# Kernel tuning notes

Hardware: AMD Instinct MI355X
Metric: run time of the kernel (lower is better)

## Reference

```python
"""Hybrid decoder trunk with parallel head groups (Hymba-style) mixing a causal
Conformer convolution module and stick-breaking attention.

Inputs:
  x : (BATCH, SEQ, D_MODEL) float32 residual stream
  p : (DEPTH, BATCH, SEQ, PLE_DIM) float32 per-layer input embeddings
  plus stacked per-layer parameters (leading axis DEPTH) and a final norm gain.
Output:
  (BATCH, SEQ, D_MODEL) float32

Per layer i:
  hn = RMSNorm(h)
  u  = hn @ W_in[i]  -> columns split into
       attention group: q, k, v, gate   (ATTN_DIM each, N_HEADS x HEAD_DIM)
       conv group     : glu_value, glu_gate, gate (CONV_DIM each)
  attention: stick-breaking, strictly causal, no positional encoding,
       swept in 128-query blocks; per-head RMSNorm; * silu(gate)
  conv: GLU -> causal depthwise conv (width 31) -> LayerNorm over channels ->
       swish -> pointwise projection; RMSNorm; * silu(gate)
  h = h + concat(attn, conv) @ W_out[i]
  h = h + (p[i] @ W_ple[i]) * sigmoid(RMSNorm(h) @ W_ple_gate[i])
Final RMSNorm.
"""
import jax, jax.numpy as jnp
from jax import lax
import numpy as np

D_MODEL = 1024
BATCH = 8
SEQ = 2048
DEPTH = 2

D_MIX = D_MODEL
ATTN_DIM = D_MIX // 2
CONV_DIM = D_MIX - ATTN_DIM
HEAD_DIM = 64
N_HEADS = ATTN_DIM // HEAD_DIM
CONV_WIDTH = 31
Q_BLOCK = 128
PLE_DIM = 256
D_IN = 4 * ATTN_DIM + 3 * CONV_DIM
EPS = 1e-6


def rms_norm(x, g):
    xf = x.astype(jnp.float32)
    y = xf * lax.rsqrt(jnp.mean(xf * xf, axis=-1, keepdims=True) + EPS)
    return (y * g.astype(jnp.float32)).astype(x.dtype)


def layer_norm(x, g, b):
    xf = x.astype(jnp.float32)
    mu = jnp.mean(xf, axis=-1, keepdims=True)
    xc = xf - mu
    y = xc * lax.rsqrt(jnp.mean(xc * xc, axis=-1, keepdims=True) + EPS)
    return (y * g.astype(jnp.float32) + b.astype(jnp.float32)).astype(x.dtype)


def stick_breaking_attention(q, k, v):
    """q, k, v: (B, S, H, Dh). Strictly causal stick-breaking attention.
    A[t,s] = sigmoid(z_ts) * prod_{s<j<t} (1 - sigmoid(z_tj)), s < t, computed in
    log space with a reverse cumulative sum of log(1 - beta) terms."""
    S = q.shape[1]
    scale = HEAD_DIM ** -0.5
    outs = []
    for blk in range(S // Q_BLOCK):
        q0 = blk * Q_BLOCK
        kend = q0 + Q_BLOCK
        qb = q[:, q0:kend]
        kb = k[:, :kend]
        vb = v[:, :kend]
        z = jnp.einsum('bqhd,bkhd->bhqk', qb, kb).astype(jnp.float32) * scale
        qpos = q0 + jnp.arange(Q_BLOCK)[:, None]
        kpos = jnp.arange(kend)[None, :]
        causal = kpos < qpos
        log_1m_beta = jnp.where(causal, -jax.nn.softplus(z), 0.0)
        suffix = lax.cumsum(log_1m_beta, axis=3, reverse=True) - log_1m_beta
        log_a = jax.nn.log_sigmoid(z) + suffix
        a = jnp.where(causal, jnp.exp(log_a), 0.0)
        outs.append(jnp.einsum('bhqk,bkhd->bqhd', a.astype(v.dtype), vb))
    return jnp.concatenate(outs, axis=1)


def causal_depthwise_conv(x, w, b):
    """x: (B, S, C); w: (CONV_WIDTH, C); b: (C,). Left-padded so out[t] uses x[<=t]."""
    rhs = w[:, None, :].astype(x.dtype)
    y = lax.conv_general_dilated(
        x, rhs, window_strides=(1,), padding=((CONV_WIDTH - 1, 0),),
        dimension_numbers=('NWC', 'WIO', 'NWC'), feature_group_count=x.shape[-1])
    return y + b.astype(x.dtype)


def setup_inputs(seed: int = 0) -> dict:
    key = jax.random.key(seed)
    ks = jax.random.split(key, 16)
    f32 = jnp.float32
    nrm = lambda k, shape, s: jax.random.normal(k, shape, f32) * s
    return {
        "x": nrm(ks[0], (BATCH, SEQ, D_MODEL), 1.0),
        "p": nrm(ks[1], (DEPTH, BATCH, SEQ, PLE_DIM), 1.0),
        "norm_g": 1.0 + nrm(ks[2], (DEPTH, D_MODEL), 0.02),
        "w_in": nrm(ks[3], (DEPTH, D_MODEL, D_IN), D_MODEL ** -0.5),
        "attn_out_g": 1.0 + nrm(ks[4], (DEPTH, HEAD_DIM), 0.02),
        "dw_w": nrm(ks[5], (DEPTH, CONV_WIDTH, CONV_DIM), CONV_WIDTH ** -0.5),
        "dw_b": nrm(ks[6], (DEPTH, CONV_DIM), 0.02),
        "conv_ln_g": 1.0 + nrm(ks[7], (DEPTH, CONV_DIM), 0.02),
        "conv_ln_b": nrm(ks[8], (DEPTH, CONV_DIM), 0.02),
        "w_pw": nrm(ks[9], (DEPTH, CONV_DIM, CONV_DIM), CONV_DIM ** -0.5),
        "conv_out_g": 1.0 + nrm(ks[10], (DEPTH, CONV_DIM), 0.02),
        "w_out": nrm(ks[11], (DEPTH, D_MIX, D_MODEL), D_MIX ** -0.5),
        "ple_norm_g": 1.0 + nrm(ks[12], (DEPTH, D_MODEL), 0.02),
        "w_ple_gate": nrm(ks[13], (DEPTH, D_MODEL, D_MODEL), D_MODEL ** -0.5),
        "w_ple": nrm(ks[14], (DEPTH, PLE_DIM, D_MODEL), PLE_DIM ** -0.5),
        "final_g": 1.0 + nrm(ks[15], (D_MODEL,), 0.02),
    }


def reference(x, p, norm_g, w_in, attn_out_g, dw_w, dw_b, conv_ln_g, conv_ln_b,
              w_pw, conv_out_g, w_out, ple_norm_g, w_ple_gate, w_ple, final_g):
    B, S, _ = x.shape
    split_at = np.cumsum([ATTN_DIM, ATTN_DIM, ATTN_DIM, ATTN_DIM,
                          CONV_DIM, CONV_DIM])
    h = x
    for i in range(DEPTH):
        hn = rms_norm(h, norm_g[i])
        u = hn @ w_in[i]
        q, k, v, g_attn, c_val, c_gate, g_conv = jnp.split(u, split_at, axis=-1)

        heads = lambda t: t.reshape(B, S, N_HEADS, HEAD_DIM)
        o = stick_breaking_attention(heads(q), heads(k), heads(v))
        o = rms_norm(o, attn_out_g[i]).reshape(B, S, ATTN_DIM)
        y_attn = o * jax.nn.silu(g_attn)

        c = c_val * jax.nn.sigmoid(c_gate)
        c = causal_depthwise_conv(c, dw_w[i], dw_b[i])
        c = jax.nn.silu(layer_norm(c, conv_ln_g[i], conv_ln_b[i]))
        c = c @ w_pw[i]
        y_conv = rms_norm(c, conv_out_g[i]) * jax.nn.silu(g_conv)

        y = jnp.concatenate([y_attn, y_conv], axis=-1) @ w_out[i]
        h = h + y

        gate = jax.nn.sigmoid(rms_norm(h, ple_norm_g[i]) @ w_ple_gate[i])
        h = h + (p[i].astype(h.dtype) @ w_ple[i]) * gate
    return rms_norm(h, final_g)
```

## Files before the change

kernel.hip:

```cpp
#include <hip/hip_runtime.h>
#include <hip/hip_cooperative_groups.h>
#include <cstdio>
#include <cstdint>
namespace cg = cooperative_groups;
namespace pg8 {
#define PG8_LAS __attribute__((address_space(3)))
typedef unsigned short bf16_t;
typedef short bf16x8 __attribute__((ext_vector_type(8)));
typedef float f32x4 __attribute__((ext_vector_type(4)));
typedef unsigned u32x4 __attribute__((ext_vector_type(4)));
constexpr int BM = 256, BK = 64, HALF = 128, HTB = HALF * BK * 2  , STAGE_BYTES = 8 * HTB, NXCD = 8, WGM = 8;

__host__ __device__ __forceinline__ int lds_byte(int r, int c) { const int st = (r >> 4) * 2 + (c >> 5), rr = r & 15, cc = c & 31, ob = rr * 64 + cc * 2; return st * 1024 + (ob ^ (((ob >> 9) & 1) << 5)); }
__host__ __device__ __forceinline__ void stage_rc(int b, int& R, int& C) { const int st = b / 1024, sb = b % 1024, swz = sb ^ (((sb >> 9) & 1) << 5); R = (st >> 1) * 16 + swz / 64; C = (st & 1) * 32 + (swz % 64) / 2; }
__host__ __device__ __forceinline__ int perm32(int rho) { const int n = rho >> 4, i = rho & 15; return 8 * (i >> 2) + 4 * n + (i & 3); }

struct Unit { int pm, pn; };
struct Gemm { const bf16_t* A; const bf16_t* Bt; int M, N, K; };

struct StaticOrder {
    int nM, nN, nwg, G, c;
    __host__ __device__ void init(int M, int N, int G_, int c_) { nM = M / BM; nN = N / BM; nwg = nM * nN; G = G_; c = c_; }
    __host__ __device__ bool next(int i, Unit& u) const {
        const long L = (long)i * G + c; if (L >= nwg) return false;
// ... 29 lines not shown
#define PG8_WAIT_V(n) asm volatile("s_waitcnt vmcnt(" #n ")" ::: "memory")
#define PG8_WAIT_L(n) asm volatile("s_waitcnt lgkmcnt(" #n ")" ::: "memory")
#define PG8_BAR __builtin_amdgcn_s_barrier()
#define PG8_SCHED __builtin_amdgcn_sched_barrier(0)
    Unit cur, nxt; int ui = 0;
    if (!S.next(0, cur)) return;
    f32x4 acc[2][2][4][2];
#pragma unroll
    for (int a = 0; a < 2; ++a)
#pragma unroll
        for (int b = 0; b < 2; ++b)
#pragma unroll
            for (int m = 0; m < 4; ++m)
#pragma unroll
                for (int n = 0; n < 2; ++n) acc[a][b][m][n] = (f32x4){0.f, 0.f, 0.f, 0.f};
    bf16x8 At[4][2], B0[2][2], B1[2][2];
    const char* cA = (const char*)g.A + (size_t)cur.pm * tstep; const char* cB = (const char*)g.Bt + (size_t)cur.pn * tstep;
    S.a_ready(cur);
    if constexpr (SP2) {
        PG8_STAGE(PG8_SB(0, 0), cB, voffB); PG8_STAGE(PG8_SB(0, 1), cB + hstep, voffB); PG8_STAGE(PG8_SA(0, 0), cA, voffA); PG8_STAGE(PG8_SA(0, 1), cA + hstep, voffA);
        if (wr == 1) PG8_BAR;
        PG8_WAIT_V(2); PG8_BAR;
        PG8_STAGE(PG8_SB(1, 0), cB + kstep, voffB); PG8_STAGE(PG8_SA(1, 0), cA + kstep, voffA); PG8_STAGE(PG8_SB(1, 1), cB + hstep + kstep, voffB);
        PG8_WAIT_V(6); PG8_BAR;
    } else {
        PG8_STAGE(PG8_SB(0, 0), cB, voffB); PG8_STAGE(PG8_SA(0, 0), cA, voffA); PG8_STAGE(PG8_SB(0, 1), cB + hstep, voffB); PG8_STAGE(PG8_SA(0, 1), cA + hstep, voffA);
        if (wr == 1) PG8_BAR;
        PG8_WAIT_V(4); PG8_BAR;
        PG8_STAGE(PG8_SB(1, 0), cB + kstep, voffB); PG8_STAGE(PG8_SA(1, 0), cA + kstep, voffA); PG8_STAGE(PG8_SB(1, 1), cB + hstep + kstep, voffB);
        PG8_WAIT_V(6); PG8_BAR;
    }
    for (;;) {
        const bool has_next = S.next(ui + 1, nxt);
        const char* nA = has_next ? (const char*)g.A + (size_t)nxt.pm * tstep : cA; const char* nB = has_next ? (const char*)g.Bt + (size_t)nxt.pn * tstep : cB;
        for (int t = 0; t < nt; t += 2) {
            if constexpr (Epi::MID_T > 0) { if (t == Epi::MID_T) E.mid(acc, cur); }
            const bool last = (t == nt - 2);
            const char* a1 = cA + (size_t)(t + 1) * kstep;
            const char* a2 = last ? nA : cA + (size_t)(t + 2) * kstep; const char* b2 = last ? nB : cB + (size_t)(t + 2) * kstep;
            const char* a3 = a2 + kstep; const char* b3 = b2 + kstep;
            if (last && has_next) S.a_ready(nxt);
            if constexpr (SP2) {
            PG8_LDB(B0, 0, 0); PG8_LDB(B1, 0, 1); PG8_SCHED; PG8_LDA(At, 0, 0); PG8_STAGE(PG8_SA(1, 1), a1 + hstep, voffA);
            PG8_WAIT_V(8); PG8_WAIT_L(0); PG8_BAR; PG8_MMA(0, 0, At, B0); PG8_MMA(0, 1, At, B1); PG8_BAR; PG8_SCHED;
            PG8_LDA(At, 0, 1); PG8_STAGE(PG8_SB(0, 0), b2, voffB); PG8_STAGE(PG8_SB(0, 1), b2 + hstep, voffB); PG8_STAGE(PG8_SA(0, 0), a2, voffA);
            PG8_WAIT_V(8); PG8_WAIT_L(0); PG8_BAR; PG8_MMA(1, 0, At, B0); PG8_MMA(1, 1, At, B1); PG8_BAR; PG8_SCHED;
            PG8_LDB(B0, 1, 0); PG8_LDB(B1, 1, 1); PG8_SCHED; PG8_LDA(At, 1, 0); PG8_STAGE(PG8_SA(0, 1), a2 + hstep, voffA);
            PG8_WAIT_V(8); PG8_WAIT_L(0); PG8_BAR; PG8_MMA(0, 0, At, B0); PG8_MMA(0, 1, At, B1); PG8_BAR; PG8_SCHED;
            PG8_LDA(At, 1, 1); PG8_STAGE(PG8_SB(1, 0), b3, voffB); PG8_STAGE(PG8_SB(1, 1), b3 + hstep, voffB); PG8_STAGE(PG8_SA(1, 0), a3, voffA);
            PG8_WAIT_V(8); PG8_WAIT_L(0); PG8_BAR; PG8_MMA(1, 0, At, B0); PG8_MMA(1, 1, At, B1); PG8_BAR; PG8_SCHED;
            } else {
            PG8_LDB(B0, 0, 0); PG8_SCHED; PG8_LDA(At, 0, 0); PG8_STAGE(PG8_SA(1, 1), a1 + hstep, voffA);
            PG8_WAIT_L(8); PG8_BAR; PG8_WAIT_L(0); PG8_MMA(0, 0, At, B0); PG8_BAR; PG8_SCHED;
            PG8_LDB(B1, 0, 1); PG8_STAGE(PG8_SB(0, 0), b2, voffB);
            PG8_BAR; PG8_WAIT_L(0); PG8_MMA(0, 1, At, B1); PG8_BAR;
            PG8_LDA(At, 0, 1); PG8_STAGE(PG8_SA(0, 0), a2, voffA);
            PG8_BAR; PG8_WAIT_L(0); PG8_MMA(1, 0, At, B0); PG8_BAR; PG8_SCHED;
            PG8_STAGE(PG8_SB(0, 1), b2 + hstep, voffB);
            PG8_WAIT_V(6); PG8_BAR; PG8_MMA(1, 1, At, B1); PG8_BAR;
            PG8_LDB(B0, 1, 0); PG8_SCHED; PG8_LDA(At, 1, 0); PG8_STAGE(PG8_SA(0, 1), a2 + hstep, voffA);
            PG8_WAIT_L(8); PG8_BAR; PG8_WAIT_L(0); PG8_MMA(0, 0, At, B0); PG8_BAR; PG8_SCHED;
            PG8_LDB(B1, 1, 1); PG8_STAGE(PG8_SB(1, 0), b3, voffB);
            PG8_BAR; PG8_WAIT_L(0); PG8_MMA(0, 1, At, B1); PG8_BAR;
            PG8_LDA(At, 1, 1); PG8_STAGE(PG8_SA(1, 0), a3, voffA);
            PG8_BAR; PG8_WAIT_L(0); PG8_MMA(1, 0, At, B0); PG8_BAR; PG8_SCHED;
            PG8_STAGE(PG8_SB(1, 1), b3 + hstep, voffB);
            PG8_WAIT_V(6); PG8_BAR; PG8_MMA(1, 1, At, B1); PG8_BAR;
            }
        }
        if constexpr (ALIGN_EPI) { if (wr == 0) PG8_BAR; }
        if constexpr (!Epi::AFTER_DRAIN) { E(acc, cur, wr, wc, fr, fq); S.done(cur); }
        if (!has_next) break;
#pragma unroll
        for (int a = 0; a < 2; ++a)
#pragma unroll
            for (int b = 0; b < 2; ++b)
#pragma unroll
                for (int m = 0; m < 4; ++m)
#pragma unroll
                    for (int n = 0; n < 2; ++n) acc[a][b][m][n] = (f32x4){0.f, 0.f, 0.f, 0.f};
        cur = nxt; cA = nA; cB = nB; ++ui;
        if constexpr (ALIGN_EPI) { if (wr == 1) PG8_BAR; }
    }
    PG8_WAIT_V(0);
    if constexpr (!ALIGN_EPI) { if (wr == 0) PG8_BAR; }
    PG8_BAR;
    if constexpr (Epi::AFTER_DRAIN) { E.fused(acc, cur, wr, wc, fr, fq, lds, wid, lane); S.done(cur); }
#undef PG8_SA
#undef PG8_SB
#undef PG8_STAGE
#undef PG8_LDA
#undef PG8_LDB
#undef PG8_MMA
#undef PG8_WAIT_V
#undef PG8_WAIT_L
#undef PG8_BAR
#undef PG8_SCHED
}
}

#define LAS __attribute__((address_space(3)))
typedef unsigned short bf16_t;
typedef short bf16x8 __attribute__((ext_vector_type(8)));
typedef float f32x4 __attribute__((ext_vector_type(4)));
typedef float f32x2 __attribute__((ext_vector_type(2)));
typedef float f32x16 __attribute__((ext_vector_type(16)));
typedef unsigned u32x4 __attribute__((ext_vector_type(4)));
typedef unsigned u32x2 __attribute__((ext_vector_type(2)));
typedef __bf16 bf16x2_t __attribute__((ext_vector_type(2)));

constexpr int NB = 8, SEQ = 2048, DM = 1024, MT = NB * SEQ, DIN = 3584, NH = 8, HD = 64, CWID = 31, PLE = 256, CD = 512;
constexpr float EPS = 1e-6f;
constexpr float QSCALE = 0.125f * 1.4426950408889634f;

constexpr size_t MiB = 1u << 20;
constexpr size_t W_IN = 0, W_PW = 7340032, W_OUT = W_PW + 524288, W_PG = W_OUT + 2097152, W_PLE = W_PG + 2097152, W_LAYER = 12 * MiB;
static_assert(W_PLE + 524288 == W_LAYER, "weight map");
constexpr int UP = 2560, UQ = 0, UK = 512, USGA = 1024, UGLU = 1536, USGC = 2048;
constexpr size_t WS_PB = 24 * MiB, WS_HB = 40 * MiB, WS_Y = 72 * MiB, WS_VT = 104 * MiB, WS_SSA = 120 * MiB, WS_SSB = 121 * MiB, WS_SSC = 122 * MiB, WS_U = 123 * MiB;
constexpr size_t WS_H1B = WS_U  , WS_C2 = 203 * MiB, WS_EB = 219 * MiB, WS_CTL = 252 * MiB, CTL_BYTES = 16384, WS_END = WS_CTL + CTL_BYTES;
static_assert(WS_U + (size_t)MT * UP * 2 <= WS_C2, "ws map");
constexpr int LDS_BYTES = 147456;
constexpr int NPHASE = 12;
#ifndef PROBE_DUP
#define PROBE_DUP 0
#endif

__device__ __forceinline__ unsigned pk2(float lo, float hi) { f32x2 v = {lo, hi}; bf16x2_t b = __builtin_convertvector(v, bf16x2_t); return __builtin_bit_cast(unsigned, b); }
__device__ __forceinline__ float bflo(unsigned u) { return __builtin_bit_cast(float, u << 16); }
__device__ __forceinline__ float bfhi(unsigned u) { return __builtin_bit_cast(float, u & 0xffff0000u); }
__device__ __forceinline__ float fexp2(float x) { return __builtin_amdgcn_exp2f(x); }
__device__ __forceinline__ float flog2(float x) { return __builtin_amdgcn_logf(x); }
__device__ __forceinline__ float frcp(float x) { return __builtin_amdgcn_rcpf(x); }
__device__ __forceinline__ float frsq(float x) { return __builtin_amdgcn_rsqf(x); }
__device__ __forceinline__ float sigmoidf_(float x) { return frcp(1.0f + fexp2(-1.4426950408889634f * x)); }
__device__ __forceinline__ float siluf_(float x) { return x * sigmoidf_(x); }
#define MFMA32(a, b, c) __builtin_amdgcn_mfma_f32_32x32x16_bf16((a), (b), (c), 0, 0, 0)

__device__ __forceinline__ float shx(float v, int m, int lane) { return __builtin_bit_cast(float, __builtin_amdgcn_ds_bpermute((lane ^ m) << 2, __builtin_bit_cast(int, v))); }
__device__ __forceinline__ float wave_sum(float v, int lane) {
#pragma unroll
    for (int o = 1; o < 64; o <<= 1) v += shx(v, o, lane);
    return v;
}
__device__ __forceinline__ float row_rstd(const float* ss, int row, int fq, int lane) {
    const f32x4 p = *(const f32x4*)(ss + (size_t)row * 16 + fq * 4);
    float s = (p[0] + p[1]) + (p[2] + p[3]);
    s += shx(s, 16, lane); s += shx(s, 32, lane);
    return frsq(s * (1.0f / DM) + EPS);
}

struct EpiIn {
    static constexpr bool PERM = true, AFTER_DRAIN = false; static constexpr int MID_T = 0;
    bf16_t* U; bf16_t* VT; const float* ss;
    __device__ __forceinline__ void operator()(const f32x4 (&acc)[2][2][4][2], const pg8::Unit& u, int, int, int, int) const {
        int t_ = threadIdx.x; asm volatile("" : "+v"(t_));
        const int lane = t_ & 63, fr = lane & 15, fq = lane >> 4, wid_ = __builtin_amdgcn_readfirstlane(t_ >> 6), wr = wid_ >> 2, wc = wid_ & 3;
        const int pn = u.pn;
        f32x4 pp[2][4];
#pragma unroll
        for (int ai = 0; ai < 2; ++ai)
#pragma unroll
            for (int m = 0; m < 4; ++m) pp[ai][m] = *(const f32x4*)(ss + (size_t)(u.pm * 256 + ai * 128 + wr * 64 + m * 16 + fr) * 16 + fq * 4);
#pragma unroll
        for (int ai = 0; ai < 2; ++ai)
#pragma unroll
            for (int m = 0; m < 4; ++m) {
                const int row = u.pm * 256 + ai * 128 + wr * 64 + m * 16 + fr;
                float s_ = (pp[ai][m][0] + pp[ai][m][1]) + (pp[ai][m][2] + pp[ai][m][3]);
                s_ += shx(s_, 16, lane); s_ += shx(s_, 32, lane);
                const float rs = frsq(s_ * (1.0f / DM) + EPS);
#pragma unroll
                for (int bj = 0; bj < 2; ++bj) {
                    const int col0 = pn * 256 + bj * 128 + wc * 32 + 8 * fq;
                    f32x4 v0 = acc[ai][bj][m][0] * rs, v1 = acc[ai][bj][m][1] * rs;
                    if (pn < 4) {
                        const float sc = pn < 2 ? QSCALE : 1.0f;
                        v0 = v0 * sc; v1 = v1 * sc;
                        u32x4 w; w[0] = pk2(v0[0], v0[1]); w[1] = pk2(v0[2], v0[3]); w[2] = pk2(v1[0], v1[1]); w[3] = pk2(v1[2], v1[3]);
                        *(u32x4*)(U + (size_t)row * UP + col0) = w;
                    } else if (pn < 6) {
                        const int vc = col0 - 1024, hh = vc >> 6, d0 = vc & 63, b = row >> 11, s = row & 2047;
                        bf16_t* vp = VT + ((size_t)((b * NH + hh) * HD + d0)) * SEQ + s;
                        const unsigned w0 = pk2(v0[0], v0[1]), w1 = pk2(v0[2], v0[3]), w2 = pk2(v1[0], v1[1]), w3 = pk2(v1[2], v1[3]);
                        vp[0 * SEQ] = (bf16_t)(w0 & 0xffffu); vp[1 * SEQ] = (bf16_t)(w0 >> 16);
                        vp[2 * SEQ] = (bf16_t)(w1 & 0xffffu); vp[3 * SEQ] = (bf16_t)(w1 >> 16);
                        vp[4 * SEQ] = (bf16_t)(w2 & 0xffffu); vp[5 * SEQ] = (bf16_t)(w2 >> 16);
                        vp[6 * SEQ] = (bf16_t)(w3 & 0xffffu); vp[7 * SEQ] = (bf16_t)(w3 >> 16);
                    } else if (pn < 8 || pn >= 12) {
                        u32x4 w; w[0] = pk2(siluf_(v0[0]), siluf_(v0[1])); w[1] = pk2(siluf_(v0[2]), siluf_(v0[3]));
                        w[2] = pk2(siluf_(v1[0]), siluf_(v1[1])); w[3] = pk2(siluf_(v1[2]), siluf_(v1[3]));
                        *(u32x4*)(U + (size_t)row * UP + (pn < 8 ? col0 - 512 : col0 - 1024)) = w;
                    } else {
                        const int ch0 = (col0 - 2048) >> 1;
                        u32x2 w; w[0] = pk2(v0[0] * sigmoidf_(v0[1]), v0[2] * sigmoidf_(v0[3])); w[1] = pk2(v1[0] * sigmoidf_(v1[1]), v1[2] * sigmoidf_(v1[3]));
                        *(u32x2*)(U + (size_t)row * UP + UGLU + ch0) = w;
                    }
                }
                asm volatile("" ::: "memory");
            }
    }
};

struct EpiPw {
    static constexpr bool PERM = true, AFTER_DRAIN = false; static constexpr int MID_T = 0;
    const bf16_t* U; bf16_t* Y; const float* cog; float* ssC;
    __device__ __forceinline__ void operator()(const f32x4 (&acc)[2][2][4][2], const pg8::Unit& u, int, int, int, int) const {
        int t_ = threadIdx.x; asm volatile("" : "+v"(t_));
        const int lane = t_ & 63, fr = lane & 15, fq = lane >> 4, wid_ = __builtin_amdgcn_readfirstlane(t_ >> 6), wr = wid_ >> 2, wc = wid_ & 3;
#pragma unroll
        for (int ai = 0; ai < 2; ++ai)
#pragma unroll
            for (int m = 0; m < 4; ++m) {
                const int row = u.pm * 256 + ai * 128 + wr * 64 + m * 16 + fr;
                float sq = 0.f;
#pragma unroll
                for (int bj = 0; bj < 2; ++bj) {
                    const int col0 = u.pn * 256 + bj * 128 + wc * 32 + 8 * fq;
                    const f32x4 v0 = acc[ai][bj][m][0], v1 = acc[ai][bj][m][1];
                    sq += (v0[0] * v0[0] + v0[1] * v0[1]) + (v0[2] * v0[2] + v0[3] * v0[3]) + (v1[0] * v1[0] + v1[1] * v1[1]) + (v1[2] * v1[2] + v1[3] * v1[3]);
                    const f32x4 g0 = *(const f32x4*)(cog + col0), g1 = *(const f32x4*)(cog + col0 + 4);
                    const u32x4 sg = *(const u32x4*)(U + (size_t)row * UP + USGC + col0);
                    u32x4 w;
                    w[0] = pk2(v0[0] * g0[0] * bflo(sg[0]), v0[1] * g0[1] * bfhi(sg[0])); w[1] = pk2(v0[2] * g0[2] * bflo(sg[1]), v0[3] * g0[3] * bfhi(sg[1]));
                    w[2] = pk2(v1[0] * g1[0] * bflo(sg[2]), v1[1] * g1[1] * bfhi(sg[2])); w[3] = pk2(v1[2] * g1[2] * bflo(sg[3]), v1[3] * g1[3] * bfhi(sg[3]));
                    *(u32x4*)(Y + (size_t)row * DM + col0) = w;
                }
                sq += shx(sq, 16, lane); sq += shx(sq, 32, lane);
                if (fq == 0) ssC[(size_t)row * 8 + u.pn * 4 + wc] = sq;
                asm volatile("" ::: "memory");
            }
    }
};

struct EpiE {
    static constexpr bool PERM = true, AFTER_DRAIN = false; static constexpr int MID_T = 0;
    bf16_t* EB;
    __device__ __forceinline__ void operator()(const f32x4 (&acc)[2][2][4][2], const pg8::Unit& u, int, int, int, int) const {
        int t_ = threadIdx.x; asm volatile("" : "+v"(t_));
        const int lane = t_ & 63, fr = lane & 15, fq = lane >> 4, wid_ = __builtin_amdgcn_readfirstlane(t_ >> 6), wr = wid_ >> 2, wc = wid_ & 3;
#pragma unroll
        for (int ai = 0; ai < 2; ++ai)
#pragma unroll
            for (int m = 0; m < 4; ++m) {
                const int row = u.pm * 256 + ai * 128 + wr * 64 + m * 16 + fr;
#pragma unroll
                for (int bj = 0; bj < 2; ++bj) {
                    const int col0 = u.pn * 256 + bj * 128 + wc * 32 + 8 * fq;
                    const f32x4 v0 = acc[ai][bj][m][0], v1 = acc[ai][bj][m][1];
                    u32x4 w; w[0] = pk2(v0[0], v0[1]); w[1] = pk2(v0[2], v0[3]); w[2] = pk2(v1[0], v1[1]); w[3] = pk2(v1[2], v1[3]);
                    *(u32x4*)(EB + (size_t)row * DM + col0) = w;
                }
                asm volatile("" ::: "memory");
            }
    }
};

template <bool BB> struct EpiOut {
    static constexpr bool PERM = true, AFTER_DRAIN = false; static constexpr int MID_T = 8;
    const float* base; const bf16_t* baseb; bf16_t* HB; float* ss; const float* ssC;
    __device__ __forceinline__ void mid(f32x4 (&acc)[2][2][4][2], const pg8::Unit& u) const {
        int t_ = threadIdx.x; asm volatile("" : "+v"(t_));
        const int lane = t_ & 63, fr = lane & 15, fq = lane >> 4, wid_ = __builtin_amdgcn_readfirstlane(t_ >> 6), wr = wid_ >> 2;
        f32x2 pc[2][4];
#pragma unroll
        for (int ai = 0; ai < 2; ++ai)
#pragma unroll
            for (int m = 0; m < 4; ++m) pc[ai][m] = *(const f32x2*)(ssC + (size_t)(u.pm * 256 + ai * 128 + wr * 64 + m * 16 + fr) * 8 + fq * 2);
#pragma unroll
        for (int ai = 0; ai < 2; ++ai)
#pragma unroll
            for (int m = 0; m < 4; ++m) {
                const f32x2 p = pc[ai][m];
                float s = p[0] + p[1];
                s += shx(s, 16, lane); s += shx(s, 32, lane);
                const float rs = frsq(s * (1.0f / CD) + EPS);
#pragma unroll
                for (int bj = 0; bj < 2; ++bj)
#pragma unroll
                    for (int n = 0; n < 2; ++n) acc[ai][bj][m][n] = acc[ai][bj][m][n] * rs;
            }
    }
    __device__ __forceinline__ void operator()(const f32x4 (&acc)[2][2][4][2], const pg8::Unit& u, int, int, int, int) const {
        int t_ = threadIdx.x; asm volatile("" : "+v"(t_));
        const int lane = t_ & 63, fr = lane & 15, fq = lane >> 4, wid_ = __builtin_amdgcn_readfirstlane(t_ >> 6), wr = wid_ >> 2, wc = wid_ & 3;
#pragma unroll
        for (int ai = 0; ai < 2; ++ai)
#pragma unroll
            for (int mp = 0; mp < 2; ++mp) {
                f32x4 bs[2][2][2];
#pragma unroll
                for (int mm = 0; mm < 2; ++mm)
#pragma unroll
                    for (int bj = 0; bj < 2; ++bj) {
                        const size_t off = (size_t)(u.pm * 256 + ai * 128 + wr * 64 + (2 * mp + mm) * 16 + fr) * DM + u.pn * 256 + bj * 128 + wc * 32 + 8 * fq;
                        if constexpr (BB) { const u32x4 r1 = *(const u32x4*)(baseb + off); f32x4 t0 = {bflo(r1[0]), bfhi(r1[0]), bflo(r1[1]), bfhi(r1[1])}, t1 = {bflo(r1[2]), bfhi(r1[2]), bflo(r1[3]), bfhi(r1[3])}; bs[mm][bj][0] = t0; bs[mm][bj][1] = t1; }
                        else { bs[mm][bj][0] = *(const f32x4*)(base + off); bs[mm][bj][1] = *(const f32x4*)(base + off + 4); }
                    }
#pragma unroll
                for (int mm = 0; mm < 2; ++mm) {
                    const int m = 2 * mp + mm;
                    const int row = u.pm * 256 + ai * 128 + wr * 64 + m * 16 + fr;
                    float sq = 0.f;
#pragma unroll
                    for (int bj = 0; bj < 2; ++bj) {
                        const size_t off = (size_t)row * DM + u.pn * 256 + bj * 128 + wc * 32 + 8 * fq;
                        const f32x4 h0 = bs[mm][bj][0] + acc[ai][bj][m][0], h1 = bs[mm][bj][1] + acc[ai][bj][m][1];
                        u32x4 w; w[0] = pk2(h0[0], h0[1]); w[1] = pk2(h0[2], h0[3]); w[2] = pk2(h1[0], h1[1]); w[3] = pk2(h1[2], h1[3]);
                        *(u32x4*)(HB + off) = w;
                        sq += (h0[0] * h0[0] + h0[1] * h0[1]) + (h0[2] * h0[2] + h0[3] * h0[3]) + (h1[0] * h1[0] + h1[1] * h1[1]) + (h1[2] * h1[2] + h1[3] * h1[3]);
                    }
// ... 281 lines not shown
            bf16_t* cp = C2 + (size_t)(r0 + tl) * CD + lane * 4;
            *(u32x2*)cp = wa; *(u32x2*)(cp + 256) = wb;
        }
    }
}

#define XB_TMO      128
#define XB_XCNT(j)  (256  + 64 * (j))
#define XB_XSUB(j)  (1280 + 64 * (j))
#define XB_XGEN(j)  (2304 + 64 * (j))
#define XB_TOP      3328
#define XB_TOPGEN   3392
#define XCD_BAR_WORDS 3456
#define XB_SPIN_CAP (1u << 18)

__device__ __forceinline__ unsigned xb_ld(unsigned* p)              { return __hip_atomic_load(p, __ATOMIC_RELAXED, __HIP_MEMORY_SCOPE_AGENT); }
__device__ __forceinline__ unsigned xb_add(unsigned* p, unsigned v) { return __hip_atomic_fetch_add(p, v, __ATOMIC_RELAXED, __HIP_MEMORY_SCOPE_AGENT); }
__device__ __forceinline__ unsigned xb_xcc_id() { return (unsigned)__builtin_amdgcn_s_getreg((3 << 11) | 20) & 0xFu; }
#define XB_SPIN(cond, bar) do { unsigned _sp = 0; while (cond) { __builtin_amdgcn_s_sleep(1); \
    if ((++_sp & 255u) == 0u) { if (xb_ld(&(bar)[XB_TMO])) break; if (_sp > XB_SPIN_CAP) { atomicAdd(&(bar)[XB_TMO], 1u); break; } } } } while (0)

struct XcdBarrier {
    unsigned* bar; unsigned x;
    volatile LAS unsigned* st;
};

__device__ __forceinline__ XcdBarrier xcd_barrier_post(unsigned* bar, volatile LAS unsigned* st) {
    XcdBarrier b; b.bar = bar; b.x = xb_xcc_id(); b.st = st;
    if (threadIdx.x == 0) (void)xb_add(&bar[XB_XCNT(b.x)], 1u);
    return b;
}
__device__ __forceinline__ void xcd_barrier_complete(unsigned* bar, unsigned x, unsigned& nloc, unsigned& nx) {
    const unsigned G = gridDim.x * gridDim.y * gridDim.z;
    unsigned sum, cnt, mine, sp = 0u;
    for (;;) {
        sum = 0u; cnt = 0u; mine = 0u;
#pragma unroll
        for (unsigned j = 0; j < 16; ++j) { const unsigned c = xb_ld(&bar[XB_XCNT(j)]); sum += c; cnt += (c > 0u) ? 1u : 0u; mine = (j == x) ? c : mine; }
        if (sum == G) break;
        __builtin_amdgcn_s_sleep(1);
        if ((++sp & 255u) == 0u) { if (xb_ld(&bar[XB_TMO])) break; if (sp > XB_SPIN_CAP) { atomicAdd(&bar[XB_TMO], 1u); break; } }
    }
    nloc = mine > 0u ? mine : 1u; nx = cnt > 0u ? cnt : 1u;
}

__device__ __forceinline__ void xcd_barrier(const XcdBarrier& b) {
    asm volatile("s_waitcnt vmcnt(0)" ::: "memory");
    __syncthreads();
    if (threadIdx.x == 0) {
        unsigned* bar = b.bar;
        __builtin_amdgcn_s_waitcnt(0);
        unsigned nloc = b.st[0], nx = b.st[1];
        if (nloc == 0u) { xcd_barrier_complete(bar, b.x, nloc, nx); b.st[0] = nloc; b.st[1] = nx; }
        const unsigned old = xb_add(&bar[XB_XSUB(b.x)], 1u);
        const unsigned gen = old / nloc;
        if (old + 1u == (gen + 1u) * nloc) {
            __builtin_amdgcn_fence(__ATOMIC_RELEASE, "agent");
            asm volatile("s_waitcnt vmcnt(0)" ::: "memory");
            const unsigned og = xb_add(&bar[XB_TOP], 1u);
            const unsigned tg = og / nx;
            if (og + 1u == (tg + 1u) * nx) xb_add(&bar[XB_TOPGEN], 1u);
            else XB_SPIN(xb_ld(&bar[XB_TOPGEN]) == tg, bar);
            __builtin_amdgcn_fence(__ATOMIC_ACQUIRE, "agent");
            xb_add(&bar[XB_XGEN(b.x)], 1u);
            asm volatile("s_waitcnt vmcnt(0)" ::: "memory");
        } else {
            XB_SPIN(xb_ld(&bar[XB_XGEN(b.x)]) == gen, bar);
            __builtin_amdgcn_fence(__ATOMIC_ACQUIRE, "agent");
            asm volatile("s_waitcnt vmcnt(0)" ::: "memory");
        }
    }
    __syncthreads();
}

struct Params { const float* in[16]; float* out; unsigned char* ws; int ph_lo, ph_hi; };

template <int ph>
__device__ __forceinline__ void run_phase(const Params& P, LAS unsigned char* lds) {
    const int G = gridDim.x, bid = blockIdx.x;
    unsigned char* ws = P.ws;
    const float* x = P.in[0];
    float* out = P.out;
    bf16_t* HB = (bf16_t*)(ws + WS_HB); bf16_t* H1B = (bf16_t*)(ws + WS_H1B); bf16_t* Ub = (bf16_t*)(ws + WS_U); bf16_t* VT = (bf16_t*)(ws + WS_VT); bf16_t* Yb = (bf16_t*)(ws + WS_Y);
    bf16_t* C2 = (bf16_t*)(ws + WS_C2); bf16_t* EB = (bf16_t*)(ws + WS_EB);
    float* ssA = (float*)(ws + WS_SSA); float* ssB = (float*)(ws + WS_SSB); float* ssC = (float*)(ws + WS_SSC);
    int tid = threadIdx.x; asm volatile("" : "+v"(tid));
    const int lane = tid & 63, wave = __builtin_amdgcn_readfirstlane(tid >> 6);
    const int gw = bid * 8 + wave, NGW = G * 8;
    if constexpr (ph == 0) {
        LAS float* scr = (LAS float*)(lds + wave * 16384);
        for (int it = gw; it < 2 * 3072; it += NGW) {
            const int l = it / 3072; int r = it - l * 3072;
            unsigned char* wb = ws + (size_t)l * W_LAYER;
            if (r < 1792) { tr_item<true>(P.in[3] + (size_t)l * DM * DIN, DM, DIN, (bf16_t*)(wb + W_IN), P.in[2] + l * DM, scr, r, lane); continue; } r -= 1792;
            if (r < 128) { tr_item<false>(P.in[9] + (size_t)l * CD * CD, CD, CD, (bf16_t*)(wb + W_PW), nullptr, scr, r, lane); continue; } r -= 128;
            if (r < 512) { tr_item<false>(P.in[11] + (size_t)l * DM * DM, DM, DM, (bf16_t*)(wb + W_OUT), nullptr, scr, r, lane, 512); continue; } r -= 512;
            if (r < 512) { tr_item<false>(P.in[13] + (size_t)l * DM * DM, DM, DM, (bf16_t*)(wb + W_PG), P.in[12] + l * DM, scr, r, lane); continue; } r -= 512;
            tr_item<false>(P.in[14] + (size_t)l * PLE * DM, PLE, DM, (bf16_t*)(wb + W_PLE), nullptr, scr, r, lane);
        }
        for (int row = gw; row < MT; row += 2 * NGW) {
            const int row2 = row + NGW;
            const f32x4* xr = (const f32x4*)(x + (size_t)row * DM) + lane;
            const f32x4* xr2 = (const f32x4*)(x + (size_t)(row2 < MT ? row2 : row) * DM) + lane;
            f32x4 va[4], vb[4];
#pragma unroll
            for (int j = 0; j < 4; ++j) { va[j] = xr[64 * j]; vb[j] = xr2[64 * j]; }
            u32x2* ob = (u32x2*)(HB + (size_t)row * DM) + lane;
            float s = 0.f, s2 = 0.f;
#pragma unroll
            for (int j = 0; j < 4; ++j) { const f32x4 v = va[j]; s += (v[0] * v[0] + v[1] * v[1]) + (v[2] * v[2] + v[3] * v[3]); u32x2 w; w[0] = pk2(v[0], v[1]); w[1] = pk2(v[2], v[3]); ob[64 * j] = w; }
            s = wave_sum(s, lane);
            if (lane < 16) ssA[(size_t)row * 16 + lane] = (lane == 0) ? s : 0.f;
            if (row2 < MT) {
                u32x2* ob2 = (u32x2*)(HB + (size_t)row2 * DM) + lane;
#pragma unroll
                for (int j = 0; j < 4; ++j) { const f32x4 v = vb[j]; s2 += (v[0] * v[0] + v[1] * v[1]) + (v[2] * v[2] + v[3] * v[3]); u32x2 w; w[0] = pk2(v[0], v[1]); w[1] = pk2(v[2], v[3]); ob2[64 * j] = w; }
                s2 = wave_sum(s2, lane);
                if (lane < 16) ssA[(size_t)row2 * 16 + lane] = (lane == 0) ? s2 : 0.f;
            }
        }
        {
            const f32x4* pp = (const f32x4*)P.in[1]; u32x2* pb = (u32x2*)(ws + WS_PB);
            const int NV = 2 * MT * PLE / 4, stp = G * 512;
            for (int i = bid * 512 + tid; i < NV; i += 4 * stp) {
                f32x4 v[4];
#pragma unroll
                for (int j = 0; j < 4; ++j) { const int ii = i + j * stp; v[j] = pp[ii < NV ? ii : i]; }
#pragma unroll
                for (int j = 0; j < 4; ++j) { const int ii = i + j * stp; if (ii < NV) { u32x2 w; w[0] = pk2(v[j][0], v[j][1]); w[1] = pk2(v[j][2], v[j][3]); pb[ii] = w; } }
            }
        }
    } else if constexpr (ph == NPHASE - 1) {
        const float* fg = P.in[15];
        for (int row = gw; row < MT; row += 2 * NGW) {
            const int row2 = row + NGW; const bool has2 = row2 < MT; const int r2 = has2 ? row2 : row;
            const u32x4* hr = (const u32x4*)(HB + (size_t)row * DM) + lane; const u32x4* hr2 = (const u32x4*)(HB + (size_t)r2 * DM) + lane;
            const u32x4 a0 = hr[0], a1 = hr[64], b0 = hr2[0], b1 = hr2[64];
            const float p1 = (lane < 16) ? ssA[(size_t)row * 16 + lane] : 0.f, p2 = (lane < 16) ? ssA[(size_t)r2 * 16 + lane] : 0.f;
            const f32x4 g0 = *(const f32x4*)(fg + 8 * lane), g1 = *(const f32x4*)(fg + 8 * lane + 4), g2 = *(const f32x4*)(fg + 512 + 8 * lane), g3 = *(const f32x4*)(fg + 512 + 8 * lane + 4);
            const float rs = frsq(wave_sum(p1, lane) * (1.0f / DM) + EPS), rs2 = frsq(wave_sum(p2, lane) * (1.0f / DM) + EPS);
            float* o = out + (size_t)row * DM + 8 * lane;
            { f32x4 t0 = {bflo(a0[0]), bfhi(a0[0]), bflo(a0[1]), bfhi(a0[1])}, t1 = {bflo(a0[2]), bfhi(a0[2]), bflo(a0[3]), bfhi(a0[3])}, t2 = {bflo(a1[0]), bfhi(a1[0]), bflo(a1[1]), bfhi(a1[1])}, t3 = {bflo(a1[2]), bfhi(a1[2]), bflo(a1[3]), bfhi(a1[3])};
              *(f32x4*)o = t0 * rs * g0; *(f32x4*)(o + 4) = t1 * rs * g1; *(f32x4*)(o + 512) = t2 * rs * g2; *(f32x4*)(o + 516) = t3 * rs * g3; }
            if (has2) {
                float* o2 = out + (size_t)row2 * DM + 8 * lane;
                f32x4 t0 = {bflo(b0[0]), bfhi(b0[0]), bflo(b0[1]), bfhi(b0[1])}, t1 = {bflo(b0[2]), bfhi(b0[2]), bflo(b0[3]), bfhi(b0[3])}, t2 = {bflo(b1[0]), bfhi(b1[0]), bflo(b1[1]), bfhi(b1[1])}, t3 = {bflo(b1[2]), bfhi(b1[2]), bflo(b1[3]), bfhi(b1[3])};
                *(f32x4*)o2 = t0 * rs2 * g0; *(f32x4*)(o2 + 4) = t1 * rs2 * g1; *(f32x4*)(o2 + 512) = t2 * rs2 * g2; *(f32x4*)(o2 + 516) = t3 * rs2 * g3;
            }
        }
    } else {
        constexpr int l = (ph - 1) / 5, k = (ph - 1) % 5;
        unsigned char* wb = ws + (size_t)l * W_LAYER;
        if constexpr (k == 0) {
            pg8::Gemm g{HB, (const bf16_t*)(wb + W_IN), MT, DIN, DM}; pg8::StaticOrder S; S.init(MT, DIN, G, bid);
            EpiIn E{Ub, VT, ssA};
            pg8::gemm_phase<EpiIn, pg8::StaticOrder, true, true>(lds, g, S, E, threadIdx.x);
        } else if constexpr (k == 1) {
            const float* aog = P.in[4] + l * HD;
            const float* dww = P.in[5] + (size_t)l * CWID * CD; const float* dwb = P.in[6] + l * CD;
            const float* lng = P.in[7] + l * CD; const float* lnb = P.in[8] + l * CD;
#pragma unroll 1
            for (int rep_ = 0; rep_ < ((PROBE_DUP & 2) ? 2 : 1); ++rep_)
#pragma unroll 1
                for (int item = gw; item < NB * NH * (SEQ / 32); item += NGW) {
                    const int bh = item >> 6, qq = item & 63, qblk = (item >= NB * NH * (SEQ / 64)) ? 63 - qq : qq;
                    attn_wave(Ub, VT, Yb, aog, bh >> 3, bh & 7, qblk, lds);
                }
            __syncthreads();
            for (int it = bid; it < 256; it += G) {
#pragma unroll 1
                for (int uu = 0; uu < ((PROBE_DUP & 4) ? 4 : 2); ++uu) convpre_unit(Ub, C2, dww, dwb, lng, lnb, 2 * it + (uu & 1), lds);
            }
            __syncthreads();
        } else if constexpr (k == 2) {
            const int nb0 = G / 2;
            {
                pg8::Gemm g{C2, (const bf16_t*)(wb + W_PW), MT, CD, CD}; SubOrder S; S.init(MT, CD, nb0, bid);
                EpiPw E{Ub, Yb, P.in[10] + l * CD, ssC};
                pg8::gemm_phase<EpiPw, SubOrder, true, true>(lds, g, S, E, threadIdx.x);
            }
            {
                pg8::Gemm g{(const bf16_t*)(ws + WS_PB) + (size_t)l * MT * PLE, (const bf16_t*)(wb + W_PLE), MT, DM, PLE}; SubOrder S; S.init(MT, DM, G - nb0, bid - nb0);
                EpiE E{EB};
                int t2 = threadIdx.x; asm volatile("" : "+v"(t2));
                pg8::gemm_phase<EpiE, SubOrder, true, true>(lds, g, S, E, t2);
            }
        } else if constexpr (k == 3) {
            pg8::Gemm g{Yb, (const bf16_t*)(wb + W_OUT), MT, DM, DM}; pg8::StaticOrder S; S.init(MT, DM, G, bid);
            EpiOut<(l > 0)> E{x, HB, H1B, ssB, ssC};
            pg8::gemm_phase<EpiOut<(l > 0)>, pg8::StaticOrder, true, true>(lds, g, S, E, threadIdx.x);
        } else {
            pg8::Gemm g{H1B, (const bf16_t*)(wb + W_PG), MT, DM, DM}; pg8::StaticOrder S; S.init(MT, DM, G, bid);
            EpiGate<false> E{out, H1B, EB, HB, ssB, ssA, 0};
            pg8::gemm_phase<EpiGate<false>, pg8::StaticOrder, true, true>(lds, g, S, E, threadIdx.x);
            if constexpr ((PROBE_DUP & 128) != 0) { int t3 = threadIdx.x; asm volatile("" : "+v"(t3)); pg8::gemm_phase<EpiGate<false>, pg8::StaticOrder, true, true>(lds, g, S, E, t3); }
        }
    }
}

__global__ void __launch_bounds__(512, 2) fwd(Params P) {
    extern __shared__ __attribute__((aligned(16))) unsigned char lds_raw[];
    LAS unsigned char* lds = (LAS unsigned char*)lds_raw;
    const int lo = P.ph_lo, hi = P.ph_hi;
    volatile LAS unsigned* st = (volatile LAS unsigned*)(lds + LDS_BYTES - 64);
    if (threadIdx.x < 16) st[threadIdx.x] = 0u;
    __syncthreads();
    const XcdBarrier bar = xcd_barrier_post((unsigned*)(P.ws + WS_CTL), st);
#define PROBE_PH(k) ((((PROBE_DUP) & 8) && (k) == 0) || (((PROBE_DUP) & 1) && (k) == 1) || (((PROBE_DUP) & 32) && ((k) == 3 || (k) == 8)) || (((PROBE_DUP) & 16) && (k) == 4))
#define SEAM() do { if (hi > NPHASE) cg::this_grid().sync(); else xcd_barrier(bar); } while (0)
#define PHASE(k) if (lo <= (k) && (k) < hi) { run_phase<(k)>(P, lds); if constexpr (PROBE_PH(k)) { __syncthreads(); run_phase<(k)>(P, lds); } \
        if constexpr (((PROBE_DUP) & 64) != 0) { SEAM(); } if ((k) + 1 < hi) SEAM(); }
    PHASE(0) PHASE(1) PHASE(2) PHASE(3) PHASE(4) PHASE(5) PHASE(6) PHASE(7) PHASE(8) PHASE(9) PHASE(10) PHASE(11)
    if constexpr (((PROBE_DUP) & 256) != 0) { SEAM(); PHASE(0) PHASE(1) PHASE(2) PHASE(3) PHASE(4) PHASE(5) PHASE(6) PHASE(7) PHASE(8) PHASE(9) PHASE(10) PHASE(11) }
#undef PHASE
#undef SEAM
}

#ifndef MK_N_LAUNCHES
#define MK_N_LAUNCHES 1
#endif
extern "C" void kernel_launch(void* const* d_in, const int* in_sizes, int n_in, void* d_out, int out_size, void* d_ws, size_t ws_size, hipStream_t stream) {
    static int grid = 0;
    if (grid == 0) {
        if (n_in != 16 || out_size != MT * DM || ws_size < WS_END) { fprintf(stderr, "kernel_launch: unexpected shapes (n_in %d, out %d, ws %zu)\n", n_in, out_size, ws_size); grid = -1; return; }
        int dev = 0, cus = 0, per_cu = 0;
        (void)hipGetDevice(&dev);
        (void)hipDeviceGetAttribute(&cus, hipDeviceAttributeMultiprocessorCount, dev);
        if (hipFuncSetAttribute((const void*)fwd, hipFuncAttributeMaxDynamicSharedMemorySize, LDS_BYTES) != hipSuccess) { fprintf(stderr, "kernel_launch: hipFuncSetAttribute failed\n"); grid = -1; return; }
        if (hipOccupancyMaxActiveBlocksPerMultiprocessor(&per_cu, (const void*)fwd, 512, LDS_BYTES) != hipSuccess || per_cu < 1) { fprintf(stderr, "kernel_launch: occupancy query says %d\n", per_cu); per_cu = 1; }
        (void)hipGetLastError();
        grid = cus * 1;
        if (grid <= 0) grid = 256;
    }
    if (grid < 0) return;
    if (hipMemsetAsync((unsigned char*)d_ws + WS_CTL, 0, CTL_BYTES, stream) != hipSuccess) { fprintf(stderr, "kernel_launch: memset of barrier words failed\n"); return; }
    Params p{};
    for (int i = 0; i < 16; ++i) p.in[i] = (const float*)d_in[i];
    p.out = (float*)d_out; p.ws = (unsigned char*)d_ws;
#if MK_N_LAUNCHES == 1
    p.ph_lo = 0; p.ph_hi = NPHASE;
    void* args[] = {&p};
    hipError_t e = hipLaunchCooperativeKernel((const void*)fwd, dim3(grid), dim3(512), args, LDS_BYTES, stream);
    if (e != hipSuccess) fprintf(stderr, "kernel_launch: cooperative launch failed: %s (grid %d)\n", hipGetErrorString(e), grid);
#else
    for (int ph = 0; ph < NPHASE; ++ph) {
        p.ph_lo = ph; p.ph_hi = ph + 1;
        hipLaunchKernelGGL(fwd, dim3(grid), dim3(512), LDS_BYTES, stream, p);
    }
#endif
}
```

Before: 728.6 us.

## Split in-projection GEMM and overlap conv-group columns with attention phase

The in-projection GEMM now computes only the attention-group and part of the conv columns in phase 0. The remaining conv-gate columns are computed in the attention phase by half the blocks, while the other half start attention work. Attention items are redistributed into contiguous per-block ranges with an uneven split between the two block groups, and the conv preprocessing runs only on the non-GEMM blocks. This aims to shrink the standalone GEMM phase and balance load across the combined phase. It risks imbalance because the split ratio is hard-coded, and it drops the earlier reversed q-block ordering that balanced causal work.

New measurement: 708.8 us. 2.7% less time.

```diff
diff --git a/kernel.hip b/kernel.hip
--- a/kernel.hip
+++ b/kernel.hip
@@ -205,11 +205,11 @@
 
 struct EpiIn {
     static constexpr bool PERM = true, AFTER_DRAIN = false; static constexpr int MID_T = 0;
-    bf16_t* U; bf16_t* VT; const float* ss;
+    bf16_t* U; bf16_t* VT; const float* ss; int pn_off;
     __device__ __forceinline__ void operator()(const f32x4 (&acc)[2][2][4][2], const pg8::Unit& u, int, int, int, int) const {
         int t_ = threadIdx.x; asm volatile("" : "+v"(t_));
         const int lane = t_ & 63, fr = lane & 15, fq = lane >> 4, wid_ = __builtin_amdgcn_readfirstlane(t_ >> 6), wr = wid_ >> 2, wc = wid_ & 3;
-        const int pn = u.pn;
+        const int pn = u.pn + pn_off;
         f32x4 pp[2][4];
 #pragma unroll
         for (int ai = 0; ai < 2; ++ai)
@@ -797,24 +797,38 @@
         constexpr int l = (ph - 1) / 5, k = (ph - 1) % 5;
         unsigned char* wb = ws + (size_t)l * W_LAYER;
         if constexpr (k == 0) {
-            pg8::Gemm g{HB, (const bf16_t*)(wb + W_IN), MT, DIN, DM}; pg8::StaticOrder S; S.init(MT, DIN, G, bid);
-            EpiIn E{Ub, VT, ssA};
+            pg8::Gemm g{HB, (const bf16_t*)(wb + W_IN), MT, DIN - CD, DM}; pg8::StaticOrder S; S.init(MT, DIN - CD, G, bid);
+            EpiIn E{Ub, VT, ssA, 0};
             pg8::gemm_phase<EpiIn, pg8::StaticOrder, true, true>(lds, g, S, E, threadIdx.x);
         } else if constexpr (k == 1) {
             const float* aog = P.in[4] + l * HD;
             const float* dww = P.in[5] + (size_t)l * CWID * CD; const float* dwb = P.in[6] + l * CD;
             const float* lng = P.in[7] + l * CD; const float* lnb = P.in[8] + l * CD;
+            const int nb0 = G / 2; const bool gcu = bid < nb0;
+            {
+                pg8::Gemm g{HB, (const bf16_t*)(wb + W_IN) + (size_t)(DIN - CD) * DM, MT, CD, DM}; SubOrder S; S.init(MT, CD, nb0, bid);
+                EpiIn E{Ub, VT, ssA, 12};
+                pg8::gemm_phase<EpiIn, SubOrder, true, true>(lds, g, S, E, threadIdx.x);
+            }
+            __syncthreads();
+            constexpr int NITEM = NB * NH * (SEQ / 32);
+            const int n0 = (NITEM * 5 / 8) / nb0, n1 = (NITEM - n0 * nb0) / (G - nb0);
+            const int i_lo = gcu ? bid * n0 : n0 * nb0 + (bid - nb0) * n1;
+            const int i_hi = gcu ? i_lo + n0 : ((bid == G - 1) ? NITEM : i_lo + n1);
 #pragma unroll 1
-            for (int rep_ = 0; rep_ < ((PROBE_DUP & 2) ? 2 : 1); ++rep_)
+            for (int rep_ = 0; rep_ < ((PROBE_DUP & 2) ? 2 : 1); ++rep_) {
 #pragma unroll 1
-                for (int item = gw; item < NB * NH * (SEQ / 32); item += NGW) {
-                    const int bh = item >> 6, qq = item & 63, qblk = (item >= NB * NH * (SEQ / 64)) ? 63 - qq : qq;
+                for (int item = i_lo + wave; item < i_hi; item += 8) {
+                    const int bh = item >> 6, qblk = item & 63;
                     attn_wave(Ub, VT, Yb, aog, bh >> 3, bh & 7, qblk, lds);
                 }
+            }
             __syncthreads();
-            for (int it = bid; it < 256; it += G) {
+            if (!gcu) {
 #pragma unroll 1
-                for (int uu = 0; uu < ((PROBE_DUP & 4) ? 4 : 2); ++uu) convpre_unit(Ub, C2, dww, dwb, lng, lnb, 2 * it + (uu & 1), lds);
+                for (int rep_ = 0; rep_ < ((PROBE_DUP & 4) ? 2 : 1); ++rep_)
+#pragma unroll 1
+                    for (int cu = bid - nb0; cu < MT / CT; cu += G - nb0) convpre_unit(Ub, C2, dww, dwb, lng, lnb, cu, lds);
             }
             __syncthreads();
         } else if constexpr (k == 2) {
```
